# Performance work log

Hardware: AMD Instinct MI355X
Metric: run time of the kernel (lower is better)

## Reference

```python
import math
import jax
import jax.numpy as jnp
from jax import lax

D_MODEL = 1024
BATCH = 4
SEQ = 4096
DEPTH = 2

GRID_W = 64
CTX_LEN = 256
EPS = 1e-6
N_MOD = 6

MLA_HEADS = 4
Q_LORA = 256
KV_LORA = 128
QK_NOPE = 64
QK_ROPE = 32
V_HEAD = 64
MLA_WIDTH = MLA_HEADS * V_HEAD
MLA_SCALE = (QK_NOPE + QK_ROPE) ** -0.5
ROPE_THETA = 10000.0
Q_BLOCK = 128

SC_WIDTH = 256
SC_KERNEL = 3

SSD_HEADS = 8
SSD_HEAD_DIM = 64
SSD_WIDTH = SSD_HEADS * SSD_HEAD_DIM
SSD_GROUPS = 2
SSD_STATE = 64
SSD_CONV = 3
SSD_CHUNK = 128
SSD_GN = SSD_GROUPS * SSD_STATE
SSD_XBC = SSD_WIDTH + 2 * SSD_GN

D_MIX = MLA_WIDTH + SC_WIDTH + SSD_WIDTH
IN_MLA = Q_LORA + KV_LORA + QK_ROPE
IN_SC = 3 * SC_WIDTH
IN_SSD = SSD_WIDTH + SSD_XBC + 2 * SSD_HEADS
D_IN = IN_MLA + IN_SC + IN_SSD
D_FF = 4 * D_MODEL


def _rms_norm(x, g):
    xf = x.astype(jnp.float32)
    y = xf * lax.rsqrt(jnp.mean(xf * xf, axis=-1, keepdims=True) + EPS)
    return (y * g.astype(jnp.float32)).astype(x.dtype)


def _modulate(h, shift, scale):
    return h * (1 + scale) + shift


def _dwconv(x, w):
    k = w.shape[0]
    return lax.conv_general_dilated(
        x, w[:, None, :].astype(x.dtype), window_strides=(1,),
        padding=[(k // 2, k // 2)], dimension_numbers=('NWC', 'WIO', 'NWC'),
        feature_group_count=x.shape[-1])


def _axial_rope_tables(rows):
    half = QK_ROPE // 2
    inv_freq = ROPE_THETA ** (-jnp.arange(0, half, 2, dtype=jnp.float32) / half)
    row = jnp.repeat(jnp.arange(rows, dtype=jnp.float32), GRID_W)
    col = jnp.tile(jnp.arange(GRID_W, dtype=jnp.float32), rows)
    ang_r = row[:, None] * inv_freq
    ang_c = col[:, None] * inv_freq
    ang = jnp.concatenate([ang_r, ang_r, ang_c, ang_c], axis=-1)
    return jnp.cos(ang), jnp.sin(ang)


def _apply_rope(x, cos, sin):
    xf = x.astype(jnp.float32)
    a, b, c, d = jnp.split(xf, 4, axis=-1)
    rot = jnp.concatenate([-b, a, -d, c], axis=-1)
    return (xf * cos + rot * sin).astype(x.dtype)


def _split_in(u):
    return u[..., :IN_MLA], u[..., IN_MLA:IN_MLA + IN_SC], u[..., IN_MLA + IN_SC:]


def _mla_kv(u, kv_g, w_ukv, rope):
    b, l, _ = u.shape
    ckv = _rms_norm(u[..., Q_LORA:Q_LORA + KV_LORA], kv_g)
    kv = (ckv @ w_ukv).reshape(b, l, MLA_HEADS, QK_NOPE + V_HEAD)
    k_nope, v = kv[..., :QK_NOPE], kv[..., QK_NOPE:]
    k_rope = u[..., Q_LORA + KV_LORA:]
    if rope is not None:
        k_rope = _apply_rope(k_rope, rope[0], rope[1])
    k_rope = jnp.broadcast_to(k_rope[:, :, None, :], (b, l, MLA_HEADS, QK_ROPE))
    return jnp.concatenate([k_nope, k_rope], axis=-1), v


def _mla_q(u, q_g, w_uq, rope):
    b, l, _ = u.shape
    cq = _rms_norm(u[..., :Q_LORA], q_g)
    q = (cq @ w_uq).reshape(b, l, MLA_HEADS, QK_NOPE + QK_ROPE)
    if rope is not None:
        q_rope = _apply_rope(q[..., QK_NOPE:], rope[0][:, None, :], rope[1][:, None, :])
        q = jnp.concatenate([q[..., :QK_NOPE], q_rope], axis=-1)
    return q


def _softmax_attend(q, k, v):
    s = jnp.einsum('bqhd,bkhd->bhqk', q, k).astype(jnp.float32) * MLA_SCALE
    p = jax.nn.softmax(s, axis=-1).astype(v.dtype)
    return jnp.einsum('bhqk,bkhd->bqhd', p, v)


def _blocked_attention(q, k, v):
    b, l, h, d = q.shape
    nb = l // Q_BLOCK
    qb = q.reshape(b, nb, Q_BLOCK, h, d).transpose(1, 0, 2, 3, 4)
    o = lax.map(lambda qi: _softmax_attend(qi, k, v), qb)
    return o.transpose(1, 0, 2, 3, 4).reshape(b, l, h * V_HEAD)


def _short_conv(u, w):
    gate_b, gate_c, val = jnp.split(u, 3, axis=-1)
    return gate_b * _dwconv(gate_c * val, w)


def _segsum_exp(cs):
    t = cs.shape[-1]
    diff = cs[..., :, None] - cs[..., None, :]
    mask = jnp.tril(jnp.ones((t, t), dtype=bool))
    return jnp.exp(jnp.where(mask, diff, -jnp.inf))


def _ssd_chunked(xs, dt, a, bm, cm, h0):
    b, l, h, p = xs.shape
    nc = l // SSD_CHUNK
    rep = h // SSD_GROUPS
    f32 = jnp.float32
    xdt = (xs.astype(f32) * dt[..., None]).reshape(b, nc, SSD_CHUNK, h, p)
    bc = jnp.repeat(bm.astype(f32), rep, axis=2).reshape(b, nc, SSD_CHUNK, h, SSD_STATE)
    cc = jnp.repeat(cm.astype(f32), rep, axis=2).reshape(b, nc, SSD_CHUNK, h, SSD_STATE)
    la = (dt * a).reshape(b, nc, SSD_CHUNK, h).transpose(0, 3, 1, 2)
    cs = jnp.cumsum(la, axis=-1)
    scores = jnp.einsum('bclhn,bcshn->bhcls', cc, bc) * _segsum_exp(cs)
    y_diag = jnp.einsum('bhcls,bcshp->bclhp', scores, xdt)
    decay_states = jnp.exp(cs[..., -1:] - cs).transpose(0, 2, 3, 1)
    states = jnp.einsum('bclhn,bclhp->bchpn', bc, xdt * decay_states[..., None])
    states = jnp.concatenate([h0[:, None], states], axis=1)
    chunk_tot = jnp.pad(cs[..., -1], ((0, 0), (0, 0), (1, 0)))
    decay_chunk = _segsum_exp(jnp.cumsum(chunk_tot, axis=-1))
    new_states = jnp.einsum('bhzc,bchpn->bzhpn', decay_chunk, states)
    state_decay = jnp.exp(cs).transpose(0, 2, 3, 1)[..., None]
    y_off = jnp.einsum('bclhn,bchpn->bclhp', cc, new_states[:, :-1]) * state_decay
    y = (y_diag + y_off).reshape(b, l, h, p)
    return y, new_states[:, -1]


def _ssd_prepare(u, conv_w, conv_b, dt_bias):
    b, l, _ = u.shape
    z = u[..., :SSD_WIDTH]
    xbc = jax.nn.silu(_dwconv(u[..., SSD_WIDTH:SSD_WIDTH + SSD_XBC], conv_w) + conv_b)
    xs = xbc[..., :SSD_WIDTH].reshape(b, l, SSD_HEADS, SSD_HEAD_DIM)
    bm = xbc[..., SSD_WIDTH:SSD_WIDTH + SSD_GN].reshape(b, l, SSD_GROUPS, SSD_STATE)
    cm = xbc[..., SSD_WIDTH + SSD_GN:].reshape(b, l, SSD_GROUPS, SSD_STATE)
    dt_raw = u[..., SSD_WIDTH + SSD_XBC:].reshape(b, l, 2, SSD_HEADS).astype(jnp.float32)
    dt = jax.nn.softplus(dt_raw + dt_bias.astype(jnp.float32))
    return z, xs, bm, cm, dt


def _bidir_ssd(xs, bm, cm, dt, a, h0):
    flip = lambda t: jnp.flip(t, axis=1)
    xs2 = jnp.stack([xs, flip(xs)])
    bm2 = jnp.stack([bm, flip(bm)])
    cm2 = jnp.stack([cm, flip(cm)])
    dt2 = jnp.stack([dt[:, :, 0], flip(dt[:, :, 1])])
    y2, h_final = jax.vmap(_ssd_chunked)(xs2, dt2, a, bm2, cm2, h0)
    return y2[0] + flip(y2[1]), h_final


def _ssd_output(y, xs, z, d_skip, norm_g):
    b, l = z.shape[0], z.shape[1]
    y = (y + d_skip.astype(jnp.float32)[:, None] * xs.astype(jnp.float32)).reshape(b, l, SSD_WIDTH)
    g = (y * jax.nn.silu(z.astype(jnp.float32))).reshape(b, l, SSD_GROUPS, SSD_WIDTH // SSD_GROUPS)
    g = g * lax.rsqrt(jnp.mean(g * g, axis=-1, keepdims=True) + EPS)
    return (g.reshape(b, l, SSD_WIDTH) * norm_g.astype(jnp.float32)).astype(z.dtype)


def _ffn_sublayer(x, shift, scale, gate, p):
    h = _modulate(_rms_norm(x, p['g_pre_ffn']), shift, scale)
    f = jnp.square(jax.nn.relu(h @ p['w_ff1'])) @ p['w_ff2']
    return x + gate * _rms_norm(f, p['g_post_ffn'])


def _layer(x, xc, mod, mod_c, rope, need_ctx, p):
    sh1, sc1, g1, sh2, sc2, g2 = jnp.split(mod[:, None, :], N_MOD, axis=-1)
    csh1, csc1, cg1, csh2, csc2, cg2 = jnp.split(mod_c, N_MOD, axis=-1)
    bsz, lc = xc.shape[0], xc.shape[1]

    h = _modulate(_rms_norm(x, p['g_pre_mix']), sh1, sc1)
    hc = _modulate(_rms_norm(xc, p['g_pre_mix']), csh1, csc1)
    ua, us, um = _split_in(h @ p['w_in'])
    uca, ucs, ucm = _split_in(hc @ p['w_in'])

    k, v = _mla_kv(ua, p['mla_kv_norm'], p['w_ukv'], rope)
    kc, vc = _mla_kv(uca, p['mla_kv_norm'], p['w_ukv'], None)
    q = _mla_q(ua, p['mla_q_norm'], p['w_uq'], rope)
    y_att = _blocked_attention(q, jnp.concatenate([kc, k], axis=1), jnp.concatenate([vc, v], axis=1))

    y_sc = _short_conv(us, p['sc_conv_w'])

    a = -jnp.exp(p['ssd_a_log'].astype(jnp.float32))
    zc, xsc, bmc, cmc, dtc = _ssd_prepare(ucm, p['ssd_conv_w'], p['ssd_conv_b'], p['ssd_dt_bias'])
    z, xs, bm, cm, dt = _ssd_prepare(um, p['ssd_conv_w'], p['ssd_conv_b'], p['ssd_dt_bias'])
    h0 = jnp.zeros((2, bsz, SSD_HEADS, SSD_HEAD_DIM, SSD_STATE), jnp.float32)
    yc_scan, h_ctx = _bidir_ssd(xsc, bmc, cmc, dtc, a, h0)
    y_scan, _ = _bidir_ssd(xs, bm, cm, dt, a, h_ctx)
    y_ssd = _ssd_output(y_scan, xs, z, p['ssd_d'], p['ssd_norm'])

    y = jnp.concatenate([y_att, y_sc, y_ssd], axis=-1) @ p['w_out']
    x = x + g1 * _rms_norm(y, p['g_post_mix'])
    x = _ffn_sublayer(x, sh2, sc2, g2, p)

    if need_ctx:
        qc = _mla_q(uca, p['mla_q_norm'], p['w_uq'], None)
        yc_att = _softmax_attend(qc, kc, vc).reshape(bsz, lc, MLA_WIDTH)
        yc_sc = _short_conv(ucs, p['sc_conv_w'])
        yc_ssd = _ssd_output(yc_scan, xsc, zc, p['ssd_d'], p['ssd_norm'])
        yc = jnp.concatenate([yc_att, yc_sc, yc_ssd], axis=-1) @ p['w_out']
        xc = xc + cg1 * _rms_norm(yc, p['g_post_mix'])
        xc = _ffn_sublayer(xc, csh2, csc2, cg2, p)
    return x, xc


def setup_inputs(seed: int = 0) -> dict:
    key = jax.random.key(seed)
    k = jax.random.split(key, 25)
    f32 = jnp.float32
    L = DEPTH

    def nrm(i, shape, scale):
        return jax.random.normal(k[i], shape, f32) * scale

    def gain(i, shape):
        return 1.0 + 0.1 * jax.random.normal(k[i], shape, f32)

    dt0 = jnp.exp(jax.random.uniform(k[16], (L, 2, SSD_HEADS), f32, math.log(1e-3), math.log(1e-1)))
    return {
        'x': nrm(0, (BATCH, SEQ, D_MODEL), 1.0),
        'c': nrm(1, (BATCH, D_MODEL), 1.0),
        'ctx': nrm(2, (BATCH, CTX_LEN, D_MODEL), 1.0),
        'c_ctx': nrm(3, (D_MODEL,), 1.0),
        'w_mod': nrm(4, (L, D_MODEL, N_MOD * D_MODEL), 0.5 * D_MODEL ** -0.5),
        'b_mod': nrm(5, (L, N_MOD * D_MODEL), 0.02),
        'g_pre_mix': gain(6, (L, D_MODEL)),
        'w_in': nrm(7, (L, D_MODEL, D_IN), D_MODEL ** -0.5),
        'mla_q_norm': gain(8, (L, Q_LORA)),
        'w_uq': nrm(9, (L, Q_LORA, MLA_HEADS * (QK_NOPE + QK_ROPE)), Q_LORA ** -0.5),
        'mla_kv_norm': gain(10, (L, KV_LORA)),
        'w_ukv': nrm(11, (L, KV_LORA, MLA_HEADS * (QK_NOPE + V_HEAD)), KV_LORA ** -0.5),
        'sc_conv_w': nrm(12, (L, SC_KERNEL, SC_WIDTH), SC_KERNEL ** -0.5),
        'ssd_conv_w': nrm(13, (L, SSD_CONV, SSD_XBC), SSD_CONV ** -0.5),
        'ssd_conv_b': nrm(14, (L, SSD_XBC), 0.02),
        'ssd_a_log': jnp.log(jax.random.uniform(k[15], (L, 2, SSD_HEADS), f32, 1.0, 16.0)),
        'ssd_dt_bias': dt0 + jnp.log(-jnp.expm1(-dt0)),
        'ssd_d': gain(17, (L, SSD_HEADS)),
# ... rest of the reference not shown
```

## Files before the change

kernel.hip:

```cpp
#include <hip/hip_runtime.h>
#include <hip/hip_cooperative_groups.h>
#include <stdint.h>
#include <stdio.h>
namespace cg = cooperative_groups;

#ifndef MEGA
#define MEGA 1
#endif
#ifndef REP_GEMM
#define REP_GEMM 1
#endif
#ifndef REP_ATT
#define REP_ATT 1
#endif
#ifndef REP_SSD
#define REP_SSD 1
#endif

typedef unsigned short bf16_t;
using bf16x8 = __attribute__((ext_vector_type(8))) short;
using s16x4  = __attribute__((ext_vector_type(4))) short;
using f32x4  = __attribute__((ext_vector_type(4))) float;
using f32x16 = __attribute__((ext_vector_type(16))) float;
using u32x4  = __attribute__((ext_vector_type(4))) unsigned;
// ... 19 lines not shown
constexpr size_t WT_UKV = WT_UQ + (size_t)384 * 256;
constexpr size_t WT_OUT = WT_UKV + (size_t)512 * 128;
constexpr size_t WT_FF1 = WT_OUT + (size_t)1024 * 1024;
constexpr size_t WT_FF2 = WT_FF1 + (size_t)4096 * 1024;
constexpr size_t WT_ELEMS = WT_FF2 + (size_t)4096 * 1024;
constexpr size_t OFF_WT = 0;
constexpr size_t OFF_MOD = AL(OFF_WT + 2 * WT_ELEMS * 2);
constexpr size_t OFF_XC = AL(OFF_MOD + 2 * 5 * 6144 * 4);
constexpr size_t OFF_H = AL(OFF_XC + (size_t)MC * DM * 4);
constexpr size_t OFF_R1 = AL(OFF_H + (size_t)MT * DM * 2);
constexpr size_t OFF_U = OFF_R1;
constexpr size_t OFF_DT = AL(OFF_U + (size_t)MT * DIN * 2);
constexpr size_t OFF_RSTD = AL(OFF_DT + (size_t)MT * 16 * 4);
constexpr size_t OFF_QB = AL(OFF_RSTD + (size_t)MT * 2 * 4);
constexpr size_t OFF_KB = AL(OFF_QB + (size_t)MT * 384 * 2);
constexpr size_t OFF_VT = AL(OFF_KB + (size_t)NB * 4 * LK * 96 * 2);
constexpr size_t OFF_XBC = AL(OFF_VT + (size_t)NB * 4 * 64 * LK * 2);
constexpr size_t OFF_SST = AL(OFF_XBC + (size_t)MT * 768 * 2);
constexpr size_t OFF_TDEC = AL(OFF_SST + (size_t)2 * NB * NCH * 8 * 4096 * 2);
constexpr size_t OFF_SSQ = AL(OFF_TDEC + (size_t)2 * NB * NCH * 8 * 4);
constexpr size_t OFF_END1 = AL(OFF_SSQ + (size_t)MT * 8 * 4);
constexpr size_t OFF_F1 = OFF_R1;
constexpr size_t OFF_END2 = AL(OFF_F1 + (size_t)MT * DFF * 2);
constexpr size_t OFF_BAR = OFF_END1 > OFF_END2 ? OFF_END1 : OFF_END2;
constexpr size_t WS_NEED = OFF_BAR + 16384;

struct Params {
  const float *x, *c, *ctx, *c_ctx, *w_mod, *b_mod, *g_pre_mix, *w_in, *q_norm, *w_uq, *kv_norm, *w_ukv, *sc_w, *ssd_cw, *ssd_cb,
      *a_log, *dt_bias, *ssd_d, *ssd_norm, *w_out, *g_post_mix, *g_pre_ffn, *w_ff1, *w_ff2, *g_post_ffn;
  float* out;
  char* ws;
};

DI int ltid() { int t = threadIdx.x & 255; asm volatile("" : "+v"(t)); return t; }
DI int ltid512() { int t = threadIdx.x; asm volatile("" : "+v"(t)); return t; }
typedef __bf16 hbf2 __attribute__((ext_vector_type(2)));
typedef float hf2 __attribute__((ext_vector_type(2)));
DI bf16_t f2bf(float x) { return __builtin_bit_cast(bf16_t, (__bf16)x); }
DI float bf2f(unsigned v) { return __uint_as_float(v << 16); }
DI unsigned pack2(float a, float b) { hf2 v = {a, b}; return __builtin_bit_cast(unsigned, __builtin_convertvector(v, hbf2)); }
DI float lo2f(unsigned w) { return __uint_as_float(w << 16); }
DI float hi2f(unsigned w) { return __uint_as_float(w & 0xffff0000u); }
DI float wave_sum(float v) {
#pragma unroll
  for (int o = 32; o > 0; o >>= 1) v += __shfl_xor(v, o);
  return v;
}
DI float silu_f(float x) { return x / (1.f + __expf(-x)); }
DI int crow(int reg, int h) { return (reg & 3) + 8 * (reg >> 2) + 4 * h; }
DI bf16x8 pack8(const f32x16& x, int s) {
  u32x4 p;
  p[0] = pack2(x[8 * s + 0], x[8 * s + 1]); p[1] = pack2(x[8 * s + 2], x[8 * s + 3]);
  p[2] = pack2(x[8 * s + 4], x[8 * s + 5]); p[3] = pack2(x[8 * s + 6], x[8 * s + 7]);
  return __builtin_bit_cast(bf16x8, p);
}
DI const float* xin_row(const Params& p, int layer, int row) {
  if (layer == 0) return row < ML ? p.x + (size_t)row * DM : p.ctx + (size_t)(row - ML) * DM;
  return row < ML ? p.out + (size_t)row * DM : (const float*)(p.ws + OFF_XC) + (size_t)(row - ML) * DM;
}
DI float* xst_row(const Params& p, int row) {
  return row < ML ? p.out + (size_t)row * DM : (float*)(p.ws + OFF_XC) + (size_t)(row - ML) * DM;
}
DI const float* mod_ptr(const Params& p, int layer, int row, int which) {
  int bb = row < ML ? (row >> 12) : 4;
  return (const float*)(p.ws + OFF_MOD) + ((size_t)(layer * 5 + bb) * 6 + which) * DM;
}
DI bf16_t* wt_ptr(const Params& p, int layer, size_t off) { return (bf16_t*)(p.ws + OFF_WT) + (size_t)layer * WT_ELEMS + off; }
// ... 425 lines not shown
    const char* Bs = As + 16384;
#pragma unroll
    for (int ks = 0; ks < 2; ++ks) {
      bf16x8 af[4], bfr[4];
      const int so = ((ks * 4 + fq) ^ sw) * 16;
#pragma unroll
      for (int m = 0; m < 4; ++m) af[m] = *(const bf16x8*)(As + (wr * 64 + m * 16 + fr) * 128 + so);
#pragma unroll
      for (int n = 0; n < 4; ++n) bfr[n] = *(const bf16x8*)(Bs + (wc * 64 + n * 16 + fr) * 128 + so);
#pragma unroll
      for (int m = 0; m < 4; ++m)
#pragma unroll
        for (int n = 0; n < 4; ++n) acc[m][n] = MFMA16(bfr[n], af[m], acc[m][n]);
    }
    asm volatile("s_waitcnt vmcnt(0)" ::: "memory");
    __syncthreads();
  }
#pragma unroll
  for (int m = 0; m < 4; ++m)
#pragma unroll
    for (int n = 0; n < 4; ++n) epi(row0 + wr * 64 + m * 16 + fr, col0 + wc * 64 + n * 16 + fq * 4, acc[m][n]);
}

constexpr int G8_HT = 128 * 64;
DI int g8_lds_byte(int r, int c) {
  int st = (r >> 4) * 2 + (c >> 5), rr = r & 15, cc = c & 31, ob = rr * 64 + cc * 2;
  return st * 1024 + (ob ^ (((ob >> 9) & 1) << 5));
}
DI void g8_stage_rc(int b, int& R, int& C) {
  int st = b / 1024, sb = b % 1024, swz = sb ^ (((sb >> 9) & 1) << 5);
  R = (st >> 1) * 16 + swz / 64; C = (st & 1) * 32 + (swz % 64) / 2;
}
template <class Epi>
DI void gemm8_tile(const bf16_t* __restrict__ A, int lda, const bf16_t* __restrict__ Bt, int ldb, int K, int brow, int bcol, char* smem, Epi epi) {
  bf16_t* shm = (bf16_t*)smem;
  const int tid = ltid512();
#define G8_SA(b, h) (shm + ((b) * 2 + (h)) * G8_HT)
#define G8_SB(b, h) (shm + (4 + (b) * 2 + (h)) * G8_HT)
#define G8_STAGE(P, BASE, LD, br, kt) do { const bf16_t* _g = (BASE) + (size_t)(br) * (LD) + (size_t)(kt) * 64; \
    _Pragma("unroll") for (int _i = 0; _i < 2; ++_i) { int _b = tid * 16 + _i * 8192; int _r, _c; g8_stage_rc(_b, _r, _c); \
      __builtin_amdgcn_global_load_lds((const unsigned*)(_g + (size_t)_r * (LD) + _c), \
        (__attribute__((address_space(3))) unsigned*)((char*)(P) + _b), 16, 0, 0); } } while (0)
#define G8_LDA(dst, b, h) _Pragma("unroll") for (int m = 0; m < 4; ++m) _Pragma("unroll") for (int k = 0; k < 2; ++k) \
    dst[m][k] = *reinterpret_cast<const bf16x8*>((char*)G8_SA(b, h) + g8_lds_byte(wr * 64 + m * 16 + fr, k * 32 + fq * 8))
#define G8_LDB(dst, b, h) _Pragma("unroll") for (int n = 0; n < 2; ++n) _Pragma("unroll") for (int k = 0; k < 2; ++k) \
    dst[n][k] = *reinterpret_cast<const bf16x8*>((char*)G8_SB(b, h) + g8_lds_byte(wc * 32 + n * 16 + fr, k * 32 + fq * 8))
#define G8_MMA(ai, bj, At, Bx) do { __builtin_amdgcn_s_setprio(1); \
    _Pragma("unroll") for (int m = 0; m < 4; ++m) _Pragma("unroll") for (int n = 0; n < 2; ++n) _Pragma("unroll") for (int k = 0; k < 2; ++k) \
      acc[ai][bj][m][n] = __builtin_amdgcn_mfma_f32_16x16x32_bf16(Bx[n][k], At[m][k], acc[ai][bj][m][n], 0, 0, 0); \
    __builtin_amdgcn_s_setprio(0); } while (0)
#define G8_WAIT_V(n) asm volatile("s_waitcnt vmcnt(" #n ")" ::: "memory")
#define G8_WAIT_L(n) asm volatile("s_waitcnt lgkmcnt(" #n ")" ::: "memory")
#define G8_BAR __builtin_amdgcn_s_barrier()
#define G8_SCHED __builtin_amdgcn_sched_barrier(0)
  const int wid = tid >> 6, lane = tid & 63, wr = wid >> 2, wc = wid & 3, fr = lane & 15, fq = lane >> 4;
  f32x4 acc[2][2][4][2];
#pragma unroll
  for (int a = 0; a < 2; ++a)
#pragma unroll
    for (int b = 0; b < 2; ++b)
#pragma unroll
      for (int m = 0; m < 4; ++m)
#pragma unroll
        for (int n = 0; n < 2; ++n) acc[a][b][m][n] = f32x4{0.f, 0.f, 0.f, 0.f};
  bf16x8 At[4][2], B0[2][2], B1[2][2];
  const int nt = K / 64;
  G8_STAGE(G8_SB(0, 0), Bt, ldb, bcol, 0); G8_STAGE(G8_SA(0, 0), A, lda, brow, 0);
  G8_STAGE(G8_SB(0, 1), Bt, ldb, bcol + 128, 0); G8_STAGE(G8_SA(0, 1), A, lda, brow + 128, 0);
  if (wr == 1) G8_BAR;
  G8_WAIT_V(4); G8_BAR;
  G8_STAGE(G8_SB(1, 0), Bt, ldb, bcol, 1); G8_STAGE(G8_SA(1, 0), A, lda, brow, 1); G8_STAGE(G8_SB(1, 1), Bt, ldb, bcol + 128, 1);
  G8_WAIT_V(6); G8_BAR;
  for (int t = 0; t < nt - 2; t += 2) {
    G8_LDB(B0, 0, 0); G8_SCHED; G8_LDA(At, 0, 0); G8_STAGE(G8_SA(1, 1), A, lda, brow + 128, t + 1);
    G8_WAIT_L(8); G8_BAR; G8_WAIT_L(0); G8_MMA(0, 0, At, B0); G8_BAR; G8_SCHED;
    G8_LDB(B1, 0, 1); G8_STAGE(G8_SB(0, 0), Bt, ldb, bcol, t + 2);
    G8_BAR; G8_WAIT_L(0); G8_MMA(0, 1, At, B1); G8_BAR;
    G8_LDA(At, 0, 1); G8_STAGE(G8_SA(0, 0), A, lda, brow, t + 2);
    G8_BAR; G8_WAIT_L(0); G8_MMA(1, 0, At, B0); G8_BAR; G8_SCHED;
    G8_STAGE(G8_SB(0, 1), Bt, ldb, bcol + 128, t + 2);
    G8_WAIT_V(6); G8_BAR; G8_MMA(1, 1, At, B1); G8_BAR;
    G8_LDB(B0, 1, 0); G8_SCHED; G8_LDA(At, 1, 0); G8_STAGE(G8_SA(0, 1), A, lda, brow + 128, t + 2);
    G8_WAIT_L(8); G8_BAR; G8_WAIT_L(0); G8_MMA(0, 0, At, B0); G8_BAR; G8_SCHED;
    G8_LDB(B1, 1, 1); G8_STAGE(G8_SB(1, 0), Bt, ldb, bcol, t + 3);
    G8_BAR; G8_WAIT_L(0); G8_MMA(0, 1, At, B1); G8_BAR;
    G8_LDA(At, 1, 1); G8_STAGE(G8_SA(1, 0), A, lda, brow, t + 3);
    G8_BAR; G8_WAIT_L(0); G8_MMA(1, 0, At, B0); G8_BAR; G8_SCHED;
    G8_STAGE(G8_SB(1, 1), Bt, ldb, bcol + 128, t + 3);
    G8_WAIT_V(6); G8_BAR; G8_MMA(1, 1, At, B1); G8_BAR;
  }
  { G8_LDB(B0, 0, 0); G8_LDA(At, 0, 0); G8_STAGE(G8_SA(1, 1), A, lda, brow + 128, nt - 1);
    G8_BAR; G8_WAIT_L(0); G8_MMA(0, 0, At, B0); G8_BAR;
    G8_LDB(B1, 0, 1); G8_BAR; G8_WAIT_L(0); G8_MMA(0, 1, At, B1); G8_BAR;
    G8_LDA(At, 0, 1); G8_WAIT_V(4); G8_BAR; G8_WAIT_L(0); G8_MMA(1, 0, At, B0); G8_MMA(1, 1, At, B1); G8_BAR; }
  { G8_LDB(B0, 1, 0); G8_LDA(At, 1, 0); G8_WAIT_V(2); G8_BAR; G8_WAIT_L(0); G8_MMA(0, 0, At, B0); G8_BAR;
    G8_LDB(B1, 1, 1); G8_WAIT_V(0); G8_BAR; G8_WAIT_L(0); G8_MMA(0, 1, At, B1); G8_BAR;
    G8_LDA(At, 1, 1); G8_BAR; G8_WAIT_L(0); G8_MMA(1, 0, At, B0); G8_MMA(1, 1, At, B1); G8_BAR; }
  if (wr == 0) G8_BAR;
  const bool odd = fq & 1;
#pragma unroll
  for (int ai = 0; ai < 2; ++ai)
#pragma unroll
    for (int bj = 0; bj < 2; ++bj)
#pragma unroll
      for (int m = 0; m < 4; ++m) {
        const int row = brow + ai * 128 + wr * 64 + m * 16 + fr, cb = bcol + bj * 128 + wc * 32;
        epi.side(row, cb + fq * 4, acc[ai][bj][m][0]);
        epi.side(row, cb + 16 + fq * 4, acc[ai][bj][m][1]);
        const u32x2 p0 = epi.pack(acc[ai][bj][m][0]), p1 = epi.pack(acc[ai][bj][m][1]);
        const u32x2 snd = odd ? p0 : p1;
        u32x2 rcv; rcv[0] = (unsigned)__shfl_xor((int)snd[0], 16); rcv[1] = (unsigned)__shfl_xor((int)snd[1], 16);
        u32x4 o;
        if (odd) { o[0] = rcv[0]; o[1] = rcv[1]; o[2] = p1[0]; o[3] = p1[1]; }
        else     { o[0] = p0[0]; o[1] = p0[1]; o[2] = rcv[0]; o[3] = rcv[1]; }
        epi.store16(row, odd ? cb + 16 + (fq - 1) * 4 : cb + fq * 4, o);
      }
  __syncthreads();
}

struct EpiBF {
  bf16_t* out; int ldo;
  DI void side(int, int, const f32x4&) const {}
  DI u32x2 pack(const f32x4& a) const { u32x2 o; o[0] = pack2(a[0], a[1]); o[1] = pack2(a[2], a[3]); return o; }
  DI void store16(int row, int col, const u32x4& v) const { *(u32x4*)(out + (size_t)row * ldo + col) = v; }
  DI float scale(int) const { return 1.f; }
  DI void operator()(int row, int col, const f32x4& a, float) const { (*this)(row, col, a); }
  DI void operator()(int row, int col, const f32x4& a) const {
    u32x2 o; o[0] = pack2(a[0], a[1]); o[1] = pack2(a[2], a[3]);
    *(u32x2*)(out + (size_t)row * ldo + col) = o;
  }
// ... 32 lines not shown
    u32x2 o; o[0] = pack2(a[0] * r, a[1] * r); o[1] = pack2(a[2] * r, a[3] * r);
    *(u32x2*)(q + (size_t)row * 384 + col) = o;
  }
};
struct EpiKV {
  bf16_t* kb; bf16_t* vt; const float* rs;
  DI float scale(int row) const { return rs[row * 2 + 1]; }
  DI void operator()(int row, int col, const f32x4& a, float r) const {
    int b, pos;
    if (row < ML) { b = row >> 12; pos = (row & 4095) + CTX; } else { int rr = row - ML; b = rr >> 8; pos = rr & 255; }
    const int head = col >> 7, d = col & 127;
    if (d < 64) {
      u32x2 o; o[0] = pack2(a[0] * r, a[1] * r); o[1] = pack2(a[2] * r, a[3] * r);
      *(u32x2*)(kb + ((size_t)(b * 4 + head) * LK + pos) * 96 + d) = o;
    } else {
#pragma unroll
      for (int j = 0; j < 4; ++j) vt[((size_t)(b * 4 + head) * 64 + (d - 64 + j)) * LK + pos] = f2bf(a[j] * r);
    }
  }
};

struct EpiPart {
  float* part;
  DI void operator()(int row, int col, const f32x4& a) const {
    *(float4*)(part + (size_t)(row - ML) * DM + col) = make_float4(a[0], a[1], a[2], a[3]);
  }
};
DI void phase_inproj(const Params& p, int layer, int bid, int nb, char* smem) {
  EpiU epi{(bf16_t*)(p.ws + OFF_U), (float*)(p.ws + OFF_DT)};
  const int x = bid & 7, per = nb >> 3;
  for (int rep = 0; rep < REP_GEMM; ++rep)
  for (int q = bid >> 3; q < 85; q += per) {
    const int m = (x >> 1) * 17 + q / 5, n = 5 * (x & 1) + q % 5;
    gemm8_tile((const bf16_t*)(p.ws + OFF_H), DM, wt_ptr(p, layer, WT_IN), 1024, 1024, m * 256, n * 256, smem, epi);
  }
}
DI void phase_wout(const Params& p, int layer, int lid, int nvb, char* smem) {
  const int M = layer == 0 ? MT : ML;
  EpiBF epi{(bf16_t*)(p.ws + OFF_U), DM};
  const int x = lid & 7, per = nvb >> 3;
  for (int rep = 0; rep < REP_GEMM; ++rep)
  for (int q = lid >> 3; q < M / 128; q += per)
    gemm_tile<true>((const bf16_t*)(p.ws + OFF_H), DM, wt_ptr(p, layer, WT_OUT), 1024, ((q >> 3) * 8 + x) * 128, (q & 7) * 128, smem, epi, (const float*)(p.ws + OFF_SSQ));
}
DI void phase_ff1(const Params& p, int layer, int bid, int nb, int vbid, int nvb, char* smem, char* smem_half) {
  EpiRelu2 epi{(bf16_t*)(p.ws + OFF_F1), DFF};
  const int x = bid & 7, per = nb >> 3;
  for (int rep = 0; rep < REP_GEMM; ++rep) {
    for (int q = bid >> 3; q < 128; q += per) {
      const int m = (x >> 2) * 32 + (q >> 2), n = 4 * (x & 3) + (q & 3);
      gemm8_tile((const bf16_t*)(p.ws + OFF_H), DM, wt_ptr(p, layer, WT_FF1), 1024, 1024, m * 256, n * 256, smem, epi);
    }
    if (layer == 0)
      for (int it = vbid; it < (MC / 128) * 32; it += nvb)
        gemm_tile_glds((const bf16_t*)(p.ws + OFF_H), DM, wt_ptr(p, layer, WT_FF1), 1024, 1024, ML + (it / 32) * 128, (it % 32) * 128, smem_half, epi);
  }
}
DI void phase_ff2(const Params& p, int layer, int bid, int nb, int vbid, int nvb, char* smem, char* smem_half) {
  EpiBF epi{(bf16_t*)(p.ws + OFF_H), DM};
  const int x = bid & 7, per = nb >> 3;
  for (int rep = 0; rep < REP_GEMM; ++rep) {
    for (int q = bid >> 3; q < 32; q += per) {
      const int T = x * 32 + q;
      gemm8_tile((const bf16_t*)(p.ws + OFF_F1), DFF, wt_ptr(p, layer, WT_FF2), 4096, 4096, (T >> 2) * 256, (T & 3) * 256, smem, epi);
    }
    if (layer == 0)
      for (int it = vbid; it < (MC / 128) * 8 * 4; it += nvb) {
        const int tile = it >> 2, ks = it & 3;
        EpiPart ep{(float*)(p.ws + OFF_END2) + (size_t)ks * MC * DM};
        gemm_tile_glds((const bf16_t*)(p.ws + OFF_F1) + ks * 1024, DFF, wt_ptr(p, layer, WT_FF2) + ks * 1024, 4096, 1024, ML + (tile >> 3) * 128, (tile & 7) * 128, smem_half, ep);
      }
  }
}

DI int chunk_row0(int b, int tc) { return tc < 2 ? ML + b * CTX + tc * 128 : b * SEQ + (tc - 2) * 128; }
constexpr int BST = 72;
constexpr int TST = 136;
DI void load_tile_T(bf16_t* dst, const bf16_t* __restrict__ src, int ldg) {
  const int tid = ltid();
#pragma unroll
  for (int i = 0; i < 4; ++i) {
    int c = tid + 256 * i, tok = c & 127, pc = c >> 7;
    u32x4 v = *(const u32x4*)(src + (size_t)tok * ldg + pc * 8);
#pragma unroll
// ... 174 lines not shown
  bf16_t* YM = (bf16_t*)(p.ws + OFF_H);
  float ssq = 0.f;
  u32x2 xvv[2][4], zvv[2][4];
#pragma unroll
  for (int pt = 0; pt < 2; ++pt)
#pragma unroll
    for (int q = 0; q < 4; ++q) {
      const int pp = 32 * pt + 8 * q + 4 * hh;
      xvv[pt][q] = *(const u32x2*)(XBC + (size_t)row * 768 + h * 64 + pp);
      zvv[pt][q] = *(const u32x2*)(U + (size_t)row * DIN + U_Z + h * 64 + pp);
    }
#pragma unroll
  for (int pt = 0; pt < 2; ++pt)
#pragma unroll
    for (int q = 0; q < 4; ++q) {
      const int pp = 32 * pt + 8 * q + 4 * hh;
      const u32x2 xv = xvv[pt][q], zv = zvv[pt][q];
      float y0 = (yacc[pt][4 * q + 0] + Dh * lo2f(xv[0])) * silu_f(lo2f(zv[0]));
      float y1 = (yacc[pt][4 * q + 1] + Dh * hi2f(xv[0])) * silu_f(hi2f(zv[0]));
      float y2 = (yacc[pt][4 * q + 2] + Dh * lo2f(xv[1])) * silu_f(lo2f(zv[1]));
      float y3 = (yacc[pt][4 * q + 3] + Dh * hi2f(xv[1])) * silu_f(hi2f(zv[1]));
      u32x2 o; o[0] = pack2(y0, y1); o[1] = pack2(y2, y3);
      float r0 = lo2f(o[0]), r1 = hi2f(o[0]), r2 = lo2f(o[1]), r3 = hi2f(o[1]);
      ssq += r0 * r0 + r1 * r1 + r2 * r2 + r3 * r3;
      *(u32x2*)(YM + (size_t)row * DM + 512 + h * 64 + pp) = o;
    }
  ssq += __shfl_xor(ssq, 32);
  if (hh == 0) ((float*)(p.ws + OFF_SSQ))[(size_t)row * 8 + h] = ssq;
  __syncthreads();
}

constexpr int KST = 104;
constexpr int VST = 68;
DI void attn_item(const Params& p, int b, int head, int qrow0, int t0, bool lat, int nkeys, char* smem) {
  bf16_t* Ks = (bf16_t*)smem;
  bf16_t* Vs = Ks + 64 * KST;
  const int tid = ltid(), w = tid >> 6, lane = tid & 63, r = lane & 31, hh = lane >> 5;
  const bf16_t* QB = (const bf16_t*)(p.ws + OFF_QB);
  const bf16_t* KB = (const bf16_t*)(p.ws + OFF_KB) + (size_t)(b * 4 + head) * LK * 96;
  const bf16_t* VT = (const bf16_t*)(p.ws + OFF_VT) + (size_t)(b * 4 + head) * 64 * LK;
  const float qscale = 0.10206207261596575f * 1.4426950408889634f;
  const int qrow = qrow0 + w * 32 + r;
  const int t = t0 + w * 32 + r;
  bf16x8 qf[6];
  {
    const bf16_t* src = QB + (size_t)qrow * 384 + head * 96;
#pragma unroll
    for (int s = 0; s < 4; ++s) {
      u32x4 v = *(const u32x4*)(src + 16 * s + 8 * hh);
      u32x4 o;
#pragma unroll
      for (int j = 0; j < 4; ++j) o[j] = pack2(lo2f(v[j]) * qscale, hi2f(v[j]) * qscale);
      qf[s] = __builtin_bit_cast(bf16x8, o);
    }
#pragma unroll
    for (int s = 4; s < 6; ++s) {
      u32x4 va = *(const u32x4*)(src + 16 * s), vb = *(const u32x4*)(src + 16 * s + 8);
      float posf = s == 4 ? (float)(t >> 6) : (float)(t & 63);
      float o[8];
#pragma unroll
      for (int j = 0; j < 8; ++j) {
        float a = (j & 1) ? hi2f(va[j >> 1]) : lo2f(va[j >> 1]);
        float bb = (j & 1) ? hi2f(vb[j >> 1]) : lo2f(vb[j >> 1]);
        float res;
        if (lat) {
          float invf = exp2f(-(float)(2 * j) * (13.287712379549449f / 16.f));
// ... 104 lines not shown
    for (int s = 0; s < 4; ++s) {
      u32x4 v = *(const u32x4*)(src + 16 * s + 8 * hh);
      u32x4 o;
#pragma unroll
      for (int j = 0; j < 4; ++j) o[j] = pack2(lo2f(v[j]) * qscale, hi2f(v[j]) * qscale);
      qf[s] = __builtin_bit_cast(bf16x8, o);
    }
#pragma unroll
    for (int s = 4; s < 6; ++s) {
      u32x4 va = *(const u32x4*)(src + 16 * s), vb = *(const u32x4*)(src + 16 * s + 8);
      float posf = s == 4 ? (float)(t >> 6) : (float)(t & 63);
      float o[8];
#pragma unroll
      for (int j = 0; j < 8; ++j) {
        float a = (j & 1) ? hi2f(va[j >> 1]) : lo2f(va[j >> 1]);
        float bb = (j & 1) ? hi2f(vb[j >> 1]) : lo2f(vb[j >> 1]);
        float res;
        if (lat) {
          float invf = exp2f(-(float)(2 * j) * (13.287712379549449f / 16.f));
          float rev = posf * invf * 0.15915494309189535f;
          float cs = __builtin_amdgcn_cosf(rev), sn = __builtin_amdgcn_sinf(rev);
          res = hh == 0 ? a * cs - bb * sn : bb * cs + a * sn;
        } else res = hh == 0 ? a : bb;
        o[j] = res * qscale;
      }
      u32x4 ov; ov[0] = pack2(o[0], o[1]); ov[1] = pack2(o[2], o[3]); ov[2] = pack2(o[4], o[5]); ov[3] = pack2(o[6], o[7]);
      qf[s] = __builtin_bit_cast(bf16x8, ov);
    }
  }
  f32x16 oacc[2];
#pragma unroll
  for (int i = 0; i < 16; ++i) { oacc[0][i] = 0.f; oacc[1][i] = 0.f; }
  float m = -1e30f, lsum = 0.f;
  u32x4 rk[3], rv[2];
  auto gload = [&](int key0) {
    rk[0] = *(const u32x4*)(KB + (size_t)key0 * 96 + tid * 8);
    if (tid < 256) rk[1] = *(const u32x4*)(KB + (size_t)key0 * 96 + (512 + tid) * 8);
    rv[0] = *(const u32x4*)(VT + (size_t)(tid >> 3) * LK + key0 + (tid & 7) * 8);
  };
  gload(0);
  const int NT = nkeys / 64;
  for (int kt = 0; kt < NT; ++kt) {
    *(u32x4*)(Ks + (tid / 12) * KST + (tid % 12) * 8) = rk[0];
    if (tid < 256) { const int c = 512 + tid; *(u32x4*)(Ks + (c / 12) * KST + (c % 12) * 8) = rk[1]; }
    {
      bf16_t* d = Vs + (tid >> 3) * VST + (tid & 7) * 8;
      u32x2 a; a[0] = rv[0][0]; a[1] = rv[0][1];
      u32x2 bq; bq[0] = rv[0][2]; bq[1] = rv[0][3];
      *(u32x2*)d = a; *(u32x2*)(d + 4) = bq;
    }
    __syncthreads();
    if (kt + 1 < NT) gload((kt + 1) * 64);
    f32x16 sacc[2];
#pragma unroll
    for (int i = 0; i < 16; ++i) { sacc[0][i] = 0.f; sacc[1][i] = 0.f; }
#pragma unroll
    for (int s = 0; s < 6; ++s)
#pragma unroll
      for (int k2 = 0; k2 < 2; ++k2) {
        bf16x8 af = *(const bf16x8*)(Ks + (32 * k2 + r) * KST + 16 * s + 8 * hh);
        sacc[k2] = MFMA32(af, qf[s], sacc[k2]);
      }
    float mx = sacc[0][0];
#pragma unroll
    for (int i = 0; i < 16; ++i) { mx = fmaxf(mx, sacc[0][i]); mx = fmaxf(mx, sacc[1][i]); }
    mx = fmaxf(mx, __shfl_xor(mx, 32));
    const float mn = fmaxf(m, mx);
    const float alpha = __builtin_amdgcn_exp2f(m - mn);
    m = mn;
    float ps = 0.f;
#pragma unroll
    for (int i = 0; i < 16; ++i) {
      sacc[0][i] = __builtin_amdgcn_exp2f(sacc[0][i] - mn); sacc[1][i] = __builtin_amdgcn_exp2f(sacc[1][i] - mn);
      ps += sacc[0][i] + sacc[1][i];
    }
    lsum = lsum * alpha + ps;
#pragma unroll
    for (int i = 0; i < 16; ++i) { oacc[0][i] *= alpha; oacc[1][i] *= alpha; }
#pragma unroll
    for (int k2 = 0; k2 < 2; ++k2)
#pragma unroll
      for (int s2 = 0; s2 < 2; ++s2) {
        bf16x8 pf = pack8(sacc[k2], s2);
        int kb0 = 32 * k2 + 16 * s2 + 4 * hh;
#pragma unroll
        for (int d = 0; d < 2; ++d) {
          u32x2 lo = *(const u32x2*)(Vs + (32 * d + r) * VST + kb0);
          u32x2 hi = *(const u32x2*)(Vs + (32 * d + r) * VST + kb0 + 8);
          u32x4 va; va[0] = lo[0]; va[1] = lo[1]; va[2] = hi[0]; va[3] = hi[1];
          oacc[d] = MFMA32(__builtin_bit_cast(bf16x8, va), pf, oacc[d]);
        }
      }
    __syncthreads();
  }
  lsum += __shfl_xor(lsum, 32);
  const float inv = 1.f / lsum;
  bf16_t* YM = (bf16_t*)(p.ws + OFF_H) + (size_t)qrow * DM + head * 64;
#pragma unroll
  for (int d = 0; d < 2; ++d)
#pragma unroll
    for (int q = 0; q < 4; ++q) {
      u32x2 o; o[0] = pack2(oacc[d][4 * q] * inv, oacc[d][4 * q + 1] * inv); o[1] = pack2(oacc[d][4 * q + 2] * inv, oacc[d][4 * q + 3] * inv);
      *(u32x2*)(YM + 32 * d + 8 * q + 4 * hh) = o;
    }
}

DI void phase_qkv(const Params& p, int layer, int bid, int nb, char* smem) {
  const int MQ = layer == 0 ? MT : ML;
  const int nq = (MQ / 128) * 3, nkv = (MT / 128) * 4, nst = NB * NCH * 8;
  const float* RS = (const float*)(p.ws + OFF_RSTD);
  EpiQ eq{(bf16_t*)(p.ws + OFF_QB), RS};
  EpiKV ekv{(bf16_t*)(p.ws + OFF_KB), (bf16_t*)(p.ws + OFF_VT), RS};
  const bf16_t* U = (const bf16_t*)(p.ws + OFF_U);
  for (int it = bid; it < nq + nkv + nst; it += nb) {
    if (it < nq) gemm_tile<false>(U, DIN, wt_ptr(p, layer, WT_UQ), 256, (it / 3) * 128, (it % 3) * 128, smem, eq);
    else if (it < nq + nkv) { int j = it - nq; gemm_tile<false>(U + U_CKV, DIN, wt_ptr(p, layer, WT_UKV), 128, (j / 4) * 128, (j % 4) * 128, smem, ekv); }
    else { int j = it - nq - nkv; for (int rep = 0; rep < REP_SSD; ++rep) ssd_state_item(p, layer, j / (NCH * 8), (j / 8) % NCH, j & 7, smem); }
  }
}
DI void phase_att(const Params& p, int layer, int bid, int nb, int vbid, int nvb, char* smem, char* sh) {
  for (int it = bid; it < 256; it += nb) {
    const int x = it & 7, j = it >> 3, bh = 2 * x + (j >> 4), qb = j & 15, b = bh >> 2, head = bh & 3;
    for (int rep = 0; rep < REP_ATT; ++rep) attn_item8(p, b, head, b * SEQ + qb * 256, qb * 256, true, LK, smem);
  }
  const int nctx = layer == 0 ? 32 : 0, npass = 512;
// ... 79 lines not shown

struct Ids { int bid, nb, vbid, nvb, lid; };
DI void run_phase(const Params& p, int ph, int layer, const Ids& id, char* smem, char* sh) {
  switch (ph) {
    case PH_PREP0: phase_prep0(p, id.vbid, id.nvb, sh); break;
    case PH_H0: phase_h0(p, id.vbid, id.nvb); break;
    case PH_INPROJ: phase_inproj(p, layer, id.bid, id.nb, smem); break;
    case PH_PREP: phase_prep(p, layer, id.vbid, id.nvb); break;
    case PH_QKV: phase_qkv(p, layer, id.vbid, id.nvb, sh); break;
    case PH_ATT: phase_att(p, layer, id.bid, id.nb, id.vbid, id.nvb, smem, sh); break;
    case PH_SSDOUT: phase_ssdout(p, layer, id.vbid, id.nvb, sh); break;
    case PH_WOUT: phase_wout(p, layer, id.lid, id.nvb, sh); break;
    case PH_POSTMIX: phase_postmix(p, layer, id.vbid, id.nvb); break;
    case PH_FF1: phase_ff1(p, layer, id.bid, id.nb, id.vbid, id.nvb, smem, sh); break;
    case PH_FF2: phase_ff2(p, layer, id.bid, id.nb, id.vbid, id.nvb, smem, sh); break;
    case PH_POSTFFN: phase_postffn(p, layer, id.vbid, id.nvb); break;
  }
}

__global__ void __launch_bounds__(512) mega_kernel(Params p) {
  extern __shared__ __attribute__((aligned(16))) char smem[];
  cg::grid_group grid = cg::this_grid();
  if (p.ws == nullptr) grid.sync();
  const int half = __builtin_amdgcn_readfirstlane((int)(threadIdx.x >> 8));
  Ids id;
  id.bid = blockIdx.x; id.nb = gridDim.x;
  id.vbid = 2 * id.bid + half; id.nvb = 2 * id.nb;
  id.lid = (id.bid & 7) + 8 * (2 * (id.bid >> 3) + half);
  char* sh = smem + half * SMEM_BYTES;
  volatile LAS unsigned* st = (volatile LAS unsigned*)(smem + 2 * SMEM_BYTES - 16);
  if (threadIdx.x == 0) { st[0] = 0u; st[1] = 0u; st[2] = 0u; st[3] = 0u; }
  __syncthreads();
  XcdBarrier xb = xcd_barrier_post((unsigned*)(p.ws + OFF_BAR), st);
  for (int step = 0; step < 22; ++step) {
    int ph, layer;
    if (step < 2) { ph = step; layer = 0; }
    else { int j = step - 2; layer = j / 10; ph = PH_INPROJ + j % 10; }
    typedef const void* __attribute__((address_space(4))) * KArgs;
    KArgs ka = (KArgs)__builtin_amdgcn_kernarg_segment_ptr();
    asm volatile("" : "+s"(ka));
    Params q;
    {
      const void** dst = (const void**)&q;
#pragma unroll
      for (int i = 0; i < 27; ++i) dst[i] = ka[i];
    }
    run_phase(q, ph, layer, id, smem, sh);
    if (step < 21) xcd_barrier(xb);
  }
}

extern "C" void kernel_launch(void* const* d_in, const int* in_sizes, int n_in, void* d_out, int out_size, void* d_ws, size_t ws_size,
                              hipStream_t stream) {
  if (ws_size < WS_NEED) { fprintf(stderr, "workspace too small: %zu < %zu\n", ws_size, (size_t)WS_NEED); return; }
  Params p{};
  const float** f = (const float**)&p;
  for (int i = 0; i < 25; ++i) f[i] = (const float*)d_in[i];
  p.out = (float*)d_out;
  p.ws = (char*)d_ws;
  static int grid_blocks = 0;
  if (!grid_blocks) {
    int dev = 0, cus = 0, per_cu = 0;
    hipGetDevice(&dev);
    hipDeviceGetAttribute(&cus, hipDeviceAttributeMultiprocessorCount, dev);
    hipFuncSetAttribute((const void*)mega_kernel, hipFuncAttributeMaxDynamicSharedMemorySize, 2 * SMEM_BYTES);
    hipOccupancyMaxActiveBlocksPerMultiprocessor(&per_cu, mega_kernel, 512, 2 * SMEM_BYTES);
    if (per_cu > 1) per_cu = 1;
    grid_blocks = cus * per_cu;
  }
  hipMemsetAsync((char*)d_ws + OFF_BAR, 0, XCD_BAR_WORDS * 4, stream);
  void* args[] = {&p};
  hipError_t e = hipLaunchCooperativeKernel((void*)mega_kernel, dim3(grid_blocks), dim3(512), args, 2 * SMEM_BYTES, stream);
  if (e != hipSuccess) fprintf(stderr, "cooperative launch failed: %s (grid %d)\n", hipGetErrorString(e), grid_blocks);
}
```

Measured before the change: 1.709 ms.

## Prefetch next GEMM tile, triple-buffer attention K/V, unroll megakernel phase loop

The persistent GEMM tile routine now issues the first-stage loads of the block's next output tile before the current epilogue, so the next tile skips its prologue load latency. The attention loop moves to triple-buffered LDS staging with the next tile's QK^T computed ahead of the softmax/PV of the current tile, overlapping global loads and MMA. The phase loop in the megakernel is fully unrolled into explicit calls so each phase dispatch is resolved at compile time. These add LDS use, register pressure and code size, and the prefetched loads must not conflict with the epilogue's use of shared memory.

```diff
diff --git a/kernel.hip b/kernel.hip
--- a/kernel.hip
+++ b/kernel.hip
@@ -75,7 +75,7 @@
   char* ws;
 };
 
-DI int ltid() { int t = threadIdx.x & 255; asm volatile("" : "+v"(t)); return t; }
+DI int ltid() { int t = threadIdx.x; asm volatile("" : "+v"(t)); return t & 255; }
 DI int ltid512() { int t = threadIdx.x; asm volatile("" : "+v"(t)); return t; }
 typedef __bf16 hbf2 __attribute__((ext_vector_type(2)));
 typedef float hf2 __attribute__((ext_vector_type(2)));
@@ -567,7 +567,8 @@
   R = (st >> 1) * 16 + swz / 64; C = (st & 1) * 32 + (swz % 64) / 2;
 }
 template <class Epi>
-DI void gemm8_tile(const bf16_t* __restrict__ A, int lda, const bf16_t* __restrict__ Bt, int ldb, int K, int brow, int bcol, char* smem, Epi epi) {
+DI void gemm8_tile(const bf16_t* __restrict__ A, int lda, const bf16_t* __restrict__ Bt, int ldb, int K, int brow, int bcol, char* smem, Epi epi,
+                   bool first = true, bool has_next = false, int nbrow = 0, int nbcol = 0) {
   bf16_t* shm = (bf16_t*)smem;
   const int tid = ltid512();
 #define G8_SA(b, h) (shm + ((b) * 2 + (h)) * G8_HT)
@@ -600,10 +601,13 @@
         for (int n = 0; n < 2; ++n) acc[a][b][m][n] = f32x4{0.f, 0.f, 0.f, 0.f};
   bf16x8 At[4][2], B0[2][2], B1[2][2];
   const int nt = K / 64;
-  G8_STAGE(G8_SB(0, 0), Bt, ldb, bcol, 0); G8_STAGE(G8_SA(0, 0), A, lda, brow, 0);
-  G8_STAGE(G8_SB(0, 1), Bt, ldb, bcol + 128, 0); G8_STAGE(G8_SA(0, 1), A, lda, brow + 128, 0);
+  if (first) {
+    G8_STAGE(G8_SB(0, 0), Bt, ldb, bcol, 0); G8_STAGE(G8_SA(0, 0), A, lda, brow, 0);
+    G8_STAGE(G8_SB(0, 1), Bt, ldb, bcol + 128, 0); G8_STAGE(G8_SA(0, 1), A, lda, brow + 128, 0);
+  }
   if (wr == 1) G8_BAR;
-  G8_WAIT_V(4); G8_BAR;
+  if (first) G8_WAIT_V(4); else G8_WAIT_V(0);
+  G8_BAR;
   G8_STAGE(G8_SB(1, 0), Bt, ldb, bcol, 1); G8_STAGE(G8_SA(1, 0), A, lda, brow, 1); G8_STAGE(G8_SB(1, 1), Bt, ldb, bcol + 128, 1);
   G8_WAIT_V(6); G8_BAR;
   for (int t = 0; t < nt - 2; t += 2) {
@@ -631,6 +635,10 @@
   { G8_LDB(B0, 1, 0); G8_LDA(At, 1, 0); G8_WAIT_V(2); G8_BAR; G8_WAIT_L(0); G8_MMA(0, 0, At, B0); G8_BAR;
     G8_LDB(B1, 1, 1); G8_WAIT_V(0); G8_BAR; G8_WAIT_L(0); G8_MMA(0, 1, At, B1); G8_BAR;
     G8_LDA(At, 1, 1); G8_BAR; G8_WAIT_L(0); G8_MMA(1, 0, At, B0); G8_MMA(1, 1, At, B1); G8_BAR; }
+  if (has_next) {
+    G8_STAGE(G8_SB(0, 0), Bt, ldb, nbcol, 0); G8_STAGE(G8_SA(0, 0), A, lda, nbrow, 0);
+    G8_STAGE(G8_SB(0, 1), Bt, ldb, nbcol + 128, 0); G8_STAGE(G8_SA(0, 1), A, lda, nbrow + 128, 0);
+  }
   if (wr == 0) G8_BAR;
   const bool odd = fq & 1;
 #pragma unroll
@@ -729,7 +737,9 @@
   for (int rep = 0; rep < REP_GEMM; ++rep)
   for (int q = bid >> 3; q < 85; q += per) {
     const int m = (x >> 1) * 17 + q / 5, n = 5 * (x & 1) + q % 5;
-    gemm8_tile((const bf16_t*)(p.ws + OFF_H), DM, wt_ptr(p, layer, WT_IN), 1024, 1024, m * 256, n * 256, smem, epi);
+    const int q2 = q + per, m2 = (x >> 1) * 17 + q2 / 5, n2 = 5 * (x & 1) + q2 % 5;
+    gemm8_tile((const bf16_t*)(p.ws + OFF_H), DM, wt_ptr(p, layer, WT_IN), 1024, 1024, m * 256, n * 256, smem, epi,
+               q == (bid >> 3), q2 < 85, m2 * 256, n2 * 256);
   }
 }
 DI void phase_wout(const Params& p, int layer, int lid, int nvb, char* smem) {
@@ -746,7 +756,9 @@
   for (int rep = 0; rep < REP_GEMM; ++rep) {
     for (int q = bid >> 3; q < 128; q += per) {
       const int m = (x >> 2) * 32 + (q >> 2), n = 4 * (x & 3) + (q & 3);
-      gemm8_tile((const bf16_t*)(p.ws + OFF_H), DM, wt_ptr(p, layer, WT_FF1), 1024, 1024, m * 256, n * 256, smem, epi);
+      const int q2 = q + per, m2 = (x >> 2) * 32 + (q2 >> 2), n2 = 4 * (x & 3) + (q2 & 3);
+      gemm8_tile((const bf16_t*)(p.ws + OFF_H), DM, wt_ptr(p, layer, WT_FF1), 1024, 1024, m * 256, n * 256, smem, epi,
+                 q == (bid >> 3), q2 < 128, m2 * 256, n2 * 256);
     }
     if (layer == 0)
       for (int it = vbid; it < (MC / 128) * 32; it += nvb)
@@ -987,6 +999,7 @@
 
 constexpr int KST = 104;
 constexpr int VST = 68;
+constexpr int ASTG = 64 * KST + 64 * VST;
 DI void attn_item(const Params& p, int b, int head, int qrow0, int t0, bool lat, int nkeys, char* smem) {
   bf16_t* Ks = (bf16_t*)smem;
   bf16_t* Vs = Ks + 64 * KST;
@@ -1157,35 +1170,51 @@
 #pragma unroll
   for (int i = 0; i < 16; ++i) { oacc[0][i] = 0.f; oacc[1][i] = 0.f; }
   float m = -1e30f, lsum = 0.f;
-  u32x4 rk[3], rv[2];
+  u32x4 rk[2], rv;
   auto gload = [&](int key0) {
     rk[0] = *(const u32x4*)(KB + (size_t)key0 * 96 + tid * 8);
     if (tid < 256) rk[1] = *(const u32x4*)(KB + (size_t)key0 * 96 + (512 + tid) * 8);
-    rv[0] = *(const u32x4*)(VT + (size_t)(tid >> 3) * LK + key0 + (tid & 7) * 8);
+    rv = *(const u32x4*)(VT + (size_t)(tid >> 3) * LK + key0 + (tid & 7) * 8);
   };
-  gload(0);
+  const int kro = (tid / 12) * KST + (tid % 12) * 8, kro2 = ((512 + tid) / 12) * KST + ((512 + tid) % 12) * 8;
+  auto swrite = [&](int stage) {
+    bf16_t* Kd = Ks + stage * ASTG;
+    *(u32x4*)(Kd + kro) = rk[0];
+    if (tid < 256) *(u32x4*)(Kd + kro2) = rk[1];
+    bf16_t* d = Kd + 64 * KST + (tid >> 3) * VST + (tid & 7) * 8;
+    u32x2 a; a[0] = rv[0]; a[1] = rv[1];
+    u32x2 bq; bq[0] = rv[2]; bq[1] = rv[3];
+    *(u32x2*)d = a; *(u32x2*)(d + 4) = bq;
+  };
+  auto qk = [&](int stage, f32x16 (&sa)[2]) {
+    const bf16_t* Kc = Ks + stage * ASTG;
+#pragma unroll
+    for (int i = 0; i < 16; ++i) { sa[0][i] = 0.f; sa[1][i] = 0.f; }
+#pragma unroll
+    for (int s = 0; s < 6; ++s)
+#pragma unroll
+      for (int k2 = 0; k2 < 2; ++k2) {
+        bf16x8 af = *(const bf16x8*)(Kc + (32 * k2 + r) * KST + 16 * s + 8 * hh);
+        sa[k2] = MFMA32(af, qf[s], sa[k2]);
+      }
+  };
   const int NT = nkeys / 64;
+  f32x16 sacc[2], snext[2];
+  gload(0); swrite(0);
+  gload(64);
+  __syncthreads();
+  swrite(1);
+  gload(128);
+  qk(0, sacc);
+  __syncthreads();
+  int cur = 0, nxt = 1, nn = 2;
   for (int kt = 0; kt < NT; ++kt) {
-    *(u32x4*)(Ks + (tid / 12) * KST + (tid % 12) * 8) = rk[0];
-    if (tid < 256) { const int c = 512 + tid; *(u32x4*)(Ks + (c / 12) * KST + (c % 12) * 8) = rk[1]; }
-    {
-      bf16_t* d = Vs + (tid >> 3) * VST + (tid & 7) * 8;
-      u32x2 a; a[0] = rv[0][0]; a[1] = rv[0][1];
-      u32x2 bq; bq[0] = rv[0][2]; bq[1] = rv[0][3];
-      *(u32x2*)d = a; *(u32x2*)(d + 4) = bq;
-    }
-    __syncthreads();
-    if (kt + 1 < NT) gload((kt + 1) * 64);
-    f32x16 sacc[2];
-#pragma unroll
-    for (int i = 0; i < 16; ++i) { sacc[0][i] = 0.f; sacc[1][i] = 0.f; }
-#pragma unroll
-    for (int s = 0; s < 6; ++s)
-#pragma unroll
-      for (int k2 = 0; k2 < 2; ++k2) {
-        bf16x8 af = *(const bf16x8*)(Ks + (32 * k2 + r) * KST + 16 * s + 8 * hh);
-        sacc[k2] = MFMA32(af, qf[s], sacc[k2]);
-      }
+    if (kt + 1 < NT) qk(nxt, snext);
+    if (kt + 2 < NT) {
+      swrite(nn);
+      if (kt + 3 < NT) gload((kt + 3) * 64);
+    }
+    const bf16_t* Vc = Ks + cur * ASTG + 64 * KST;
     float mx = sacc[0][0];
 #pragma unroll
     for (int i = 0; i < 16; ++i) { mx = fmaxf(mx, sacc[0][i]); mx = fmaxf(mx, sacc[1][i]); }
@@ -1210,12 +1239,14 @@
         int kb0 = 32 * k2 + 16 * s2 + 4 * hh;
 #pragma unroll
         for (int d = 0; d < 2; ++d) {
-          u32x2 lo = *(const u32x2*)(Vs + (32 * d + r) * VST + kb0);
-          u32x2 hi = *(const u32x2*)(Vs + (32 * d + r) * VST + kb0 + 8);
+          u32x2 lo = *(const u32x2*)(Vc + (32 * d + r) * VST + kb0);
+          u32x2 hi = *(const u32x2*)(Vc + (32 * d + r) * VST + kb0 + 8);
           u32x4 va; va[0] = lo[0]; va[1] = lo[1]; va[2] = hi[0]; va[3] = hi[1];
           oacc[d] = MFMA32(__builtin_bit_cast(bf16x8, va), pf, oacc[d]);
         }
       }
+    sacc[0] = snext[0]; sacc[1] = snext[1];
+    const int t3 = cur; cur = nxt; nxt = nn; nn = t3;
     __syncthreads();
   }
   lsum += __shfl_xor(lsum, 32);
@@ -1361,22 +1392,21 @@
   if (threadIdx.x == 0) { st[0] = 0u; st[1] = 0u; st[2] = 0u; st[3] = 0u; }
   __syncthreads();
   XcdBarrier xb = xcd_barrier_post((unsigned*)(p.ws + OFF_BAR), st);
-  for (int step = 0; step < 22; ++step) {
-    int ph, layer;
-    if (step < 2) { ph = step; layer = 0; }
-    else { int j = step - 2; layer = j / 10; ph = PH_INPROJ + j % 10; }
-    typedef const void* __attribute__((address_space(4))) * KArgs;
-    KArgs ka = (KArgs)__builtin_amdgcn_kernarg_segment_ptr();
-    asm volatile("" : "+s"(ka));
-    Params q;
-    {
-      const void** dst = (const void**)&q;
-#pragma unroll
-      for (int i = 0; i < 27; ++i) dst[i] = ka[i];
-    }
-    run_phase(q, ph, layer, id, smem, sh);
-    if (step < 21) xcd_barrier(xb);
-  }
+#define MK_STEP(PH, LAYER, LAST) do { \
+    typedef const void* __attribute__((address_space(4))) * KArgs; \
+    KArgs ka = (KArgs)__builtin_amdgcn_kernarg_segment_ptr(); \
+    asm volatile("" : "+s"(ka)); \
+    Params q; \
+    { const void** dst = (const void**)&q; _Pragma("unroll") for (int i = 0; i < 27; ++i) dst[i] = ka[i]; } \
+    run_phase(q, PH, LAYER, id, smem, sh); \
+    if (!(LAST)) xcd_barrier(xb); } while (0)
+  MK_STEP(PH_PREP0, 0, false);
+  MK_STEP(PH_H0, 0, false);
+  MK_STEP(PH_INPROJ, 0, false); MK_STEP(PH_PREP, 0, false); MK_STEP(PH_QKV, 0, false); MK_STEP(PH_ATT, 0, false); MK_STEP(PH_SSDOUT, 0, false);
+  MK_STEP(PH_WOUT, 0, false); MK_STEP(PH_POSTMIX, 0, false); MK_STEP(PH_FF1, 0, false); MK_STEP(PH_FF2, 0, false); MK_STEP(PH_POSTFFN, 0, false);
+  MK_STEP(PH_INPROJ, 1, false); MK_STEP(PH_PREP, 1, false); MK_STEP(PH_QKV, 1, false); MK_STEP(PH_ATT, 1, false); MK_STEP(PH_SSDOUT, 1, false);
+  MK_STEP(PH_WOUT, 1, false); MK_STEP(PH_POSTMIX, 1, false); MK_STEP(PH_FF1, 1, false); MK_STEP(PH_FF2, 1, false); MK_STEP(PH_POSTFFN, 1, true);
+#undef MK_STEP
 }
 
 extern "C" void kernel_launch(void* const* d_in, const int* in_sizes, int n_in, void* d_out, int out_size, void* d_ws, size_t ws_size,
```

Result: faster. 1.617 ms (-5.4%).
